# Kernel tuning notes

Measured on AMD Instinct MI355X. Metric: run time of the kernel, lower is better.

## Reference

```python
"""One inference step (DEPTH layers) of a hybrid chunk-causal streaming encoder.

Per layer: h = RMSNorm(x); ONE combined input projection h @ w_in whose columns are split among
  * head group A (Conformer convolution module, 512 channels): GLU -> causal depthwise conv (width 31)
    -> LayerNorm over channels -> swish
  * head group B (differential attention, 4 heads, q/k head dim 64 per map, value dim 128):
    softmax(q1 k1^T + bias) - lambda * softmax(q2 k2^T + bias) over the block-causal chunk mask,
    T5 relative-position bias (32 buckets, table shared by all layers), per-head RMSNorm * (1 - lambda_init)
  outputs concatenated over groups -> ONE output projection -> residual add;
then h2 = RMSNorm(x); PEER product-key single-neuron expert retrieval (16384 experts, 8 heads, top-16)
-> residual add. A final RMSNorm closes the trunk.

Inputs:
  x_prompt   (BATCH, SEQ, D_MODEL)            first SEQ frames of BATCH new streams (positions 0..SEQ-1)
  x_sample   (DEC_BATCH, DEC_SEQ, D_MODEL)    next frames of DEC_BATCH running streams (positions PAST_LEN..)
  cache_k    (DEPTH, DEC_BATCH, PAST_LEN, N_HEADS, 2, HEAD_DIM)  cached k1/k2 rows
  cache_v    (DEPTH, DEC_BATCH, PAST_LEN, N_HEADS, V_DIM)        cached value rows
  state_conv (DEPTH, DEC_BATCH, CONV_WIDTH-1, C_CONV)            last GLU outputs feeding the depthwise conv
  + weights.
Returns the tuple
  (y_prompt  (BATCH, SEQ, D_MODEL),
   y_sample  (DEC_BATCH, DEC_SEQ, D_MODEL),
   k_prompt  (DEPTH, BATCH, SEQ, N_HEADS, 2, HEAD_DIM),
   v_prompt  (DEPTH, BATCH, SEQ, N_HEADS, V_DIM),
   conv_prompt (DEPTH, BATCH, CONV_WIDTH-1, C_CONV),
   k_sample  (DEPTH, DEC_BATCH, DEC_SEQ, N_HEADS, 2, HEAD_DIM),
   v_sample  (DEPTH, DEC_BATCH, DEC_SEQ, N_HEADS, V_DIM),
   conv_sample (DEPTH, DEC_BATCH, CONV_WIDTH-1, C_CONV)).
"""
import math
import jax, jax.numpy as jnp
from jax import lax

D_MODEL = 1024
BATCH = 16
SEQ = 2048
DEPTH = 1
DEC_BATCH = 8
DEC_SEQ = 64
PAST_LEN = 2048

CHUNK = 64
D_MIX = D_MODEL
C_CONV = D_MIX // 2
CONV_WIDTH = 31
N_HEADS = 4
HEAD_DIM = (D_MIX - C_CONV) // (2 * N_HEADS)
V_DIM = 2 * HEAD_DIM
QK_WIDTH = N_HEADS * 2 * HEAD_DIM
ATTN_WIDTH = N_HEADS * V_DIM
D_IN = 2 * C_CONV + 2 * QK_WIDTH + ATTN_WIDTH
N_BUCKETS = 32
MAX_DISTANCE = 128
Q_BLOCK = 128
N_KEYS = 128
N_EXPERTS = N_KEYS * N_KEYS
R_HEADS = 8
TOPK = 16
D_QUERY = 256
D_HALF = D_QUERY // 2
PEER_BLOCK = 128
EPS = 1e-6
NEG = -1e30


def _lambda_init(layer):
    return 0.8 - 0.6 * math.exp(-0.3 * layer)


def _rmsnorm(x, g):
    xf = x.astype(jnp.float32)
    y = xf * lax.rsqrt(jnp.mean(xf * xf, axis=-1, keepdims=True) + EPS)
    return (y * g.astype(jnp.float32)).astype(x.dtype)


def _rel_bucket(rel):
    nb = N_BUCKETS // 2
    max_exact = nb // 2
    ret = jnp.where(rel > 0, nb, 0)
    n = jnp.abs(rel)
    nf = jnp.maximum(n, 1).astype(jnp.float32)
    large = max_exact + (jnp.log(nf / max_exact) / math.log(MAX_DISTANCE / max_exact)
                         * (nb - max_exact)).astype(jnp.int32)
    large = jnp.minimum(large, nb - 1)
    return ret + jnp.where(n < max_exact, n, large)


def _project(x, g_mix, w_in):
    B, S, _ = x.shape
    z = _rmsnorm(x, g_mix) @ w_in
    glu_in, q, k, v = jnp.split(z, [2 * C_CONV, 2 * C_CONV + QK_WIDTH, 2 * C_CONV + 2 * QK_WIDTH], axis=-1)
    a = glu_in[..., :C_CONV] * jax.nn.sigmoid(glu_in[..., C_CONV:])
    q = q.reshape(B, S, N_HEADS, 2, HEAD_DIM)
    k = k.reshape(B, S, N_HEADS, 2, HEAD_DIM)
    v = v.reshape(B, S, N_HEADS, V_DIM)
    return a, q, k, v


def _conv_branch(a, left, conv_w, conv_b, ln_g, ln_b):
    padded = jnp.concatenate([left, a], axis=1)
    y = lax.conv_general_dilated(padded, conv_w[:, None, :], window_strides=(1,), padding='VALID',
                                 dimension_numbers=('NWC', 'WIO', 'NWC'), feature_group_count=C_CONV)
    yf = (y + conv_b).astype(jnp.float32)
    mu = jnp.mean(yf, axis=-1, keepdims=True)
    var = jnp.mean((yf - mu) ** 2, axis=-1, keepdims=True)
    yn = (yf - mu) * lax.rsqrt(var + EPS) * ln_g.astype(jnp.float32) + ln_b.astype(jnp.float32)
    return jax.nn.silu(yn).astype(a.dtype), padded[:, -(CONV_WIDTH - 1):]


def _diff_attn(q, k, v, q_pos, k_pos, rel_bias, lam):
    logits = jnp.einsum('bqhmd,bkhmd->bhmqk', q, k).astype(jnp.float32) * (HEAD_DIM ** -0.5)
    bias = jnp.moveaxis(rel_bias[_rel_bucket(k_pos[None, :] - q_pos[:, None])].astype(jnp.float32), -1, 0)
    logits = logits + bias[None, :, None]
    mask = (k_pos[None, :] // CHUNK) <= (q_pos[:, None] // CHUNK)
    p = jax.nn.softmax(jnp.where(mask, logits, NEG), axis=-1)
    attn = p[:, :, 0] - lam * p[:, :, 1]
    return jnp.einsum('bhqk,bkhe->bqhe', attn.astype(v.dtype), v)


def _subln(o, g, lambda_init):
    of = o.astype(jnp.float32)
    y = of * lax.rsqrt(jnp.mean(of * of, axis=-1, keepdims=True) + EPS) * g.astype(jnp.float32)
    y = y * (1.0 - lambda_init)
    B, S = o.shape[:2]
    return y.reshape(B, S, ATTN_WIDTH).astype(o.dtype)


def _peer(h, w_query, sub_keys, peer_u, peer_v):
    B, S, D = h.shape
    T = B * S
    n_blk = -(-T // PEER_BLOCK)
    flat = jnp.pad(h.reshape(T, D), ((0, n_blk * PEER_BLOCK - T), (0, 0))).reshape(n_blk, PEER_BLOCK, D)

    def one_block(xb):
        q = (xb @ w_query).reshape(PEER_BLOCK, R_HEADS, 2, D_HALF)
        s = jnp.einsum('trpd,rpnd->trpn', q, sub_keys).astype(jnp.float32)
        s_top, i_top = lax.top_k(s, TOPK)
        cand = s_top[:, :, 0, :, None] + s_top[:, :, 1, None, :]
        cand_idx = i_top[:, :, 0, :, None] * N_KEYS + i_top[:, :, 1, None, :]
        best, pos = lax.top_k(cand.reshape(PEER_BLOCK, R_HEADS, TOPK * TOPK), TOPK)
        idx = jnp.take_along_axis(cand_idx.reshape(PEER_BLOCK, R_HEADS, TOPK * TOPK), pos, axis=-1)
        gate = jax.nn.softmax(best, axis=-1)
        act = jax.nn.gelu(jnp.einsum('trkd,td->trk', peer_u[idx], xb).astype(jnp.float32), approximate=False)
        coef = (gate * act).astype(xb.dtype)
        return jnp.einsum('trk,trkd->td', coef, peer_v[idx])

    out = lax.map(one_block, flat)
    return out.reshape(n_blk * PEER_BLOCK, D)[:T].reshape(B, S, D)


def setup_inputs(seed: int = 0) -> dict:
    key = jax.random.key(seed)
    ks = jax.random.split(key, 24)
    nrm = lambda k, shape, s: jax.random.normal(k, shape, jnp.float32) * s
    return {
        "x_prompt": nrm(ks[0], (BATCH, SEQ, D_MODEL), 1.0),
        "x_sample": nrm(ks[1], (DEC_BATCH, DEC_SEQ, D_MODEL), 1.0),
        "cache_k": nrm(ks[2], (DEPTH, DEC_BATCH, PAST_LEN, N_HEADS, 2, HEAD_DIM), 1.0),
        "cache_v": nrm(ks[3], (DEPTH, DEC_BATCH, PAST_LEN, N_HEADS, V_DIM), 1.0),
        "state_conv": nrm(ks[4], (DEPTH, DEC_BATCH, CONV_WIDTH - 1, C_CONV), 0.5),
        "g_mix": 1.0 + nrm(ks[5], (DEPTH, D_MODEL), 0.02),
        "w_in": nrm(ks[6], (DEPTH, D_MODEL, D_IN), D_MODEL ** -0.5),
        "conv_w": nrm(ks[7], (DEPTH, CONV_WIDTH, C_CONV), CONV_WIDTH ** -0.5),
        "conv_b": nrm(ks[8], (DEPTH, C_CONV), 0.02),
        "conv_ln_g": 1.0 + nrm(ks[9], (DEPTH, C_CONV), 0.02),
        "conv_ln_b": nrm(ks[10], (DEPTH, C_CONV), 0.02),
        "lambda_q1": nrm(ks[11], (DEPTH, HEAD_DIM), 0.1),
        "lambda_k1": nrm(ks[12], (DEPTH, HEAD_DIM), 0.1),
        "lambda_q2": nrm(ks[13], (DEPTH, HEAD_DIM), 0.1),
        "lambda_k2": nrm(ks[14], (DEPTH, HEAD_DIM), 0.1),
        "subln_g": 1.0 + nrm(ks[15], (DEPTH, V_DIM), 0.02),
        "rel_bias": nrm(ks[16], (N_BUCKETS, N_HEADS), 0.5),
        "w_out": nrm(ks[17], (DEPTH, D_MIX, D_MODEL), D_MIX ** -0.5),
        "g_ffn": 1.0 + nrm(ks[18], (DEPTH, D_MODEL), 0.02),
        "w_query": nrm(ks[19], (DEPTH, D_MODEL, R_HEADS * D_QUERY), D_MODEL ** -0.5),
        "sub_keys": nrm(ks[20], (DEPTH, R_HEADS, 2, N_KEYS, D_HALF), D_HALF ** -0.5),
        "peer_u": nrm(ks[21], (DEPTH, N_EXPERTS, D_MODEL), D_MODEL ** -0.5),
        "peer_v": nrm(ks[22], (DEPTH, N_EXPERTS, D_MODEL), 0.25),
        "g_final": 1.0 + nrm(ks[23], (D_MODEL,), 0.02),
    }


def reference(x_prompt, x_sample, cache_k, cache_v, state_conv, g_mix, w_in, conv_w, conv_b,
              conv_ln_g, conv_ln_b, lambda_q1, lambda_k1, lambda_q2, lambda_k2, subln_g, rel_bias,
              w_out, g_ffn, w_query, sub_keys, peer_u, peer_v, g_final):
    B, S, _ = x_prompt.shape
    Bd, Sd, _ = x_sample.shape
    past = cache_k.shape[2]
    pos_p = jnp.arange(S, dtype=jnp.int32)
    pos_s = past + jnp.arange(Sd, dtype=jnp.int32)
    pos_all = jnp.arange(past + Sd, dtype=jnp.int32)

    xp, xs = x_prompt, x_sample
    kp_l, vp_l, cp_l, ks_l, vs_l, cs_l = [], [], [], [], [], []
    for l in range(DEPTH):
        lam_init = _lambda_init(l)
        lam = (jnp.exp(jnp.sum(lambda_q1[l].astype(jnp.float32) * lambda_k1[l].astype(jnp.float32)))
               - jnp.exp(jnp.sum(lambda_q2[l].astype(jnp.float32) * lambda_k2[l].astype(jnp.float32)))
               + lam_init)

        a_p, q_p, k_p, v_p = _project(xp, g_mix[l], w_in[l])
        zero_left = jnp.zeros((B, CONV_WIDTH - 1, C_CONV), a_p.dtype)
        conv_p, tail_p = _conv_branch(a_p, zero_left, conv_w[l], conv_b[l], conv_ln_g[l], conv_ln_b[l])
        outs = []
        for start in range(0, S, Q_BLOCK):
            stop = start + Q_BLOCK
            outs.append(_diff_attn(q_p[:, start:stop], k_p[:, :stop], v_p[:, :stop],
                                   pos_p[start:stop], pos_p[:stop], rel_bias, lam))
        att_p = _subln(jnp.concatenate(outs, axis=1), subln_g[l], lam_init)
        xp = xp + jnp.concatenate([conv_p, att_p], axis=-1) @ w_out[l]
        xp = xp + _peer(_rmsnorm(xp, g_ffn[l]), w_query[l], sub_keys[l], peer_u[l], peer_v[l])

        a_s, q_s, k_s, v_s = _project(xs, g_mix[l], w_in[l])
        conv_s, tail_s = _conv_branch(a_s, state_conv[l], conv_w[l], conv_b[l], conv_ln_g[l], conv_ln_b[l])
        keys = jnp.concatenate([cache_k[l], k_s], axis=1)
        vals = jnp.concatenate([cache_v[l], v_s], axis=1)
        att_s = _subln(_diff_attn(q_s, keys, vals, pos_s, pos_all, rel_bias, lam), subln_g[l], lam_init)
        xs = xs + jnp.concatenate([conv_s, att_s], axis=-1) @ w_out[l]
        xs = xs + _peer(_rmsnorm(xs, g_ffn[l]), w_query[l], sub_keys[l], peer_u[l], peer_v[l])

        kp_l.append(k_p); vp_l.append(v_p); cp_l.append(tail_p)
        ks_l.append(k_s); vs_l.append(v_s); cs_l.append(tail_s)

    y_prompt = _rmsnorm(xp, g_final)
    y_sample = _rmsnorm(xs, g_final)
    return (y_prompt, y_sample, jnp.stack(kp_l), jnp.stack(vp_l), jnp.stack(cp_l),
            jnp.stack(ks_l), jnp.stack(vs_l), jnp.stack(cs_l))
```

## Files before the change

kernel.hip:

```cpp
#include <hip/hip_runtime.h>
#include <hip/hip_cooperative_groups.h>
#include <cstdio>
#include <cstdint>
#include <cmath>
namespace cg = cooperative_groups;
#define CE_(a, b) do { const float t_ = fmaxf(a, b); b = fminf(a, b); a = t_; } while (0)
#define SORT16_DESC(V, O) do { CE_(V[(O)+0], V[(O)+1]); CE_(V[(O)+2], V[(O)+3]); CE_(V[(O)+0], V[(O)+2]); CE_(V[(O)+1], V[(O)+3]); CE_(V[(O)+1], V[(O)+2]); CE_(V[(O)+4], V[(O)+5]); CE_(V[(O)+6], V[(O)+7]); CE_(V[(O)+4], V[(O)+6]); CE_(V[(O)+5], V[(O)+7]); CE_(V[(O)+5], V[(O)+6]); CE_(V[(O)+0], V[(O)+4]); CE_(V[(O)+2], V[(O)+6]); CE_(V[(O)+2], V[(O)+4]); CE_(V[(O)+1], V[(O)+5]); CE_(V[(O)+3], V[(O)+7]); CE_(V[(O)+3], V[(O)+5]); CE_(V[(O)+1], V[(O)+2]); CE_(V[(O)+3], V[(O)+4]); CE_(V[(O)+5], V[(O)+6]); CE_(V[(O)+8], V[(O)+9]); CE_(V[(O)+10], V[(O)+11]); CE_(V[(O)+8], V[(O)+10]); CE_(V[(O)+9], V[(O)+11]); CE_(V[(O)+9], V[(O)+10]); CE_(V[(O)+12], V[(O)+13]); CE_(V[(O)+14], V[(O)+15]); CE_(V[(O)+12], V[(O)+14]); CE_(V[(O)+13], V[(O)+15]); CE_(V[(O)+13], V[(O)+14]); CE_(V[(O)+8], V[(O)+12]); CE_(V[(O)+10], V[(O)+14]); CE_(V[(O)+10], V[(O)+12]); CE_(V[(O)+9], V[(O)+13]); CE_(V[(O)+11], V[(O)+15]); CE_(V[(O)+11], V[(O)+13]); CE_(V[(O)+9], V[(O)+10]); CE_(V[(O)+11], V[(O)+12]); CE_(V[(O)+13], V[(O)+14]); CE_(V[(O)+0], V[(O)+8]); CE_(V[(O)+4], V[(O)+12]); CE_(V[(O)+4], V[(O)+8]); CE_(V[(O)+2], V[(O)+10]); CE_(V[(O)+6], V[(O)+14]); CE_(V[(O)+6], V[(O)+10]); CE_(V[(O)+2], V[(O)+4]); CE_(V[(O)+6], V[(O)+8]); CE_(V[(O)+10], V[(O)+12]); CE_(V[(O)+1], V[(O)+9]); CE_(V[(O)+5], V[(O)+13]); CE_(V[(O)+5], V[(O)+9]); CE_(V[(O)+3], V[(O)+11]); CE_(V[(O)+7], V[(O)+15]); CE_(V[(O)+7], V[(O)+11]); CE_(V[(O)+3], V[(O)+5]); CE_(V[(O)+7], V[(O)+9]); CE_(V[(O)+11], V[(O)+13]); CE_(V[(O)+1], V[(O)+2]); CE_(V[(O)+3], V[(O)+4]); CE_(V[(O)+5], V[(O)+6]); CE_(V[(O)+7], V[(O)+8]); CE_(V[(O)+9], V[(O)+10]); CE_(V[(O)+11], V[(O)+12]); CE_(V[(O)+13], V[(O)+14]); } while (0)
#define BITONIC16_DESC(V, O) do { CE_(V[(O)+0], V[(O)+8]); CE_(V[(O)+1], V[(O)+9]); CE_(V[(O)+2], V[(O)+10]); CE_(V[(O)+3], V[(O)+11]); CE_(V[(O)+4], V[(O)+12]); CE_(V[(O)+5], V[(O)+13]); CE_(V[(O)+6], V[(O)+14]); CE_(V[(O)+7], V[(O)+15]); CE_(V[(O)+0], V[(O)+4]); CE_(V[(O)+1], V[(O)+5]); CE_(V[(O)+2], V[(O)+6]); CE_(V[(O)+3], V[(O)+7]); CE_(V[(O)+8], V[(O)+12]); CE_(V[(O)+9], V[(O)+13]); CE_(V[(O)+10], V[(O)+14]); CE_(V[(O)+11], V[(O)+15]); CE_(V[(O)+0], V[(O)+2]); CE_(V[(O)+1], V[(O)+3]); CE_(V[(O)+4], V[(O)+6]); CE_(V[(O)+5], V[(O)+7]); CE_(V[(O)+8], V[(O)+10]); CE_(V[(O)+9], V[(O)+11]); CE_(V[(O)+12], V[(O)+14]); CE_(V[(O)+13], V[(O)+15]); CE_(V[(O)+0], V[(O)+1]); CE_(V[(O)+2], V[(O)+3]); CE_(V[(O)+4], V[(O)+5]); CE_(V[(O)+6], V[(O)+7]); CE_(V[(O)+8], V[(O)+9]); CE_(V[(O)+10], V[(O)+11]); CE_(V[(O)+12], V[(O)+13]); CE_(V[(O)+14], V[(O)+15]); } while (0)
namespace pg8 {
#define PG8_LAS __attribute__((address_space(3)))
typedef unsigned short bf16_t;
typedef short bf16x8 __attribute__((ext_vector_type(8)));
typedef float f32x4 __attribute__((ext_vector_type(4)));
typedef unsigned u32x4 __attribute__((ext_vector_type(4)));
constexpr int BM = 256, BK = 64, HALF = 128, HTB = HALF * BK * 2  , STAGE_BYTES = 8 * HTB, NXCD = 8, WGM = 8;

__host__ __device__ __forceinline__ int lds_byte(int r, int c) { const int st = (r >> 4) * 2 + (c >> 5), rr = r & 15, cc = c & 31, ob = rr * 64 + cc * 2; return st * 1024 + (ob ^ (((ob >> 9) & 1) << 5)); }
__host__ __device__ __forceinline__ void stage_rc(int b, int& R, int& C) { const int st = b / 1024, sb = b % 1024, swz = sb ^ (((sb >> 9) & 1) << 5); R = (st >> 1) * 16 + swz / 64; C = (st & 1) * 32 + (swz % 64) / 2; }
__host__ __device__ __forceinline__ int perm32(int rho) { const int n = rho >> 4, i = rho & 15; return 8 * (i >> 2) + 4 * n + (i & 3); }

struct Unit { int pm, pn; };
struct Gemm { const bf16_t* A; const bf16_t* Bt; int M, N, K; };

struct StaticOrder {
// ... 448 lines not shown
    for (int o = 1; o < 64; o <<= 1) am = fmaxf(am, __shfl_xor(am, o));
    const float sc = am > 0.f ? am * (1.f / 448.f) : 1.f, inv = 1.f / sc;
#pragma unroll
    for (int j = 0; j < 4; ++j) {
        const int eb = 256 * j + 4 * lane;
        int w = __builtin_amdgcn_cvt_pk_fp8_f32(v[j][0] * inv, v[j][1] * inv, 0, false);
        w = __builtin_amdgcn_cvt_pk_fp8_f32(v[j][2] * inv, v[j][3] * inv, w, true);
        if (SLICED) *(int*)(dst_base + ((size_t)(eb >> 7) * 16384 + row) * 128 + (eb & 127)) = w;
        else *(int*)(dst_base + (size_t)row * DM + 16 * ((eb & 511) >> 3) + (eb & 7) + (eb >= 512 ? 8 : 0)) = w;
    }
    if (lane == 0) *scale_out = sc;
}

__device__ __forceinline__ void phase0(const Params& p, LAS unsigned char* lds, int tid, int lane, int wave) {
    const int gw = blockIdx.x * 8 + wave, NGW = gridDim.x * 8;
    LAS float* scr = (LAS float*)(lds + wave * 16384);
    bf16_t* WINT = (bf16_t*)(p.ws + WS_WINT);
    constexpr int I_IN = 16 * (DIN / 32);
    for (int it = gw; it < I_IN; it += NGW) transpose_item<true>(p.in[6], 1024, DIN, WINT, scr, it, lane);
    bf16_t* H = (bf16_t*)(p.ws + WS_H);
    for (int m = gw; m < NT; m += NGW) {
        const float* xr = m < NP ? p.in[0] + (size_t)m * DM : p.in[1] + (size_t)(m - NP) * DM;
        rms_row_bf16(xr, p.in[5], H + (size_t)m * DM, lane);
    }
}
__device__ __forceinline__ void prep_late(const Params& p, LAS unsigned char* lds, int tid, int lane, int wave, int rank, int nparts) {
    const int gw = rank * 8 + wave, NGW = nparts * 8;
    LAS float* scr = (LAS float*)(lds + wave * 16384);
    const size_t gt = (size_t)rank * 512 + tid, ngt = (size_t)nparts * 512;
    cvt_cache(p.in[2], (bf16_t*)(p.ws + WS_KS), gt, ngt);
    cvt_cache(p.in[3], (bf16_t*)(p.ws + WS_VS), gt, ngt);
    bf16_t* WOUTT = (bf16_t*)(p.ws + WS_WOUTT); bf16_t* WQT = (bf16_t*)(p.ws + WS_WQT);
    constexpr int I_OUT = 16 * (1024 / 32), I_Q = 16 * (2048 / 32);
    for (int it = gw; it < I_OUT + I_Q; it += NGW) {
        if (it < I_OUT) transpose_item<false>(p.in[17], 1024, 1024, WOUTT, scr, it, lane);
        else transpose_item<false>(p.in[19], 1024, 2048, WQT, scr, it - I_OUT, lane);
    }
    cvt_stream(p.in[20], (bf16_t*)(p.ws + WS_SK), (size_t)16 * 128 * 128 / 8, gt, ngt);
    for (int r = gw; r < 2 * 16384; r += NGW) {
        const int tb = r >> 14, e = r & 16383;
        if (tb) cvt_row_fp8<true>(p.in[22] + (size_t)e * DM, p.ws + WS_PV8, e, (float*)(p.ws + WS_SCV) + e, lane);
        else cvt_row_fp8<true>(p.in[21] + (size_t)e * DM, p.ws + WS_PU8, e, (float*)(p.ws + WS_SCU) + e, lane);
    }
}

namespace att {
constexpr int KPITCH = 272, VPITCH = 320;
constexpr int L_KV = 0, KV_BYTES = 64 * KPITCH + 64 * VPITCH  , L_X = 0  , L_BIAS = BIAS_OFF, L_CA = 0  , L_CW = 94 * 1024  ;
static_assert(4 * 4096 * 4 <= 2 * KV_BYTES && 2 * KV_BYTES <= L_CW && L_CW + 31 * 1024 <= RING_BYTES, "attention LDS map");

__device__ __forceinline__ int rel_bucket(int rel) {
    const int ret = rel > 0 ? 16 : 0; const int n = rel < 0 ? -rel : rel; int v;
    if (n < 8) v = n; else if (n < 12) v = 8; else if (n < 16) v = 9; else if (n < 23) v = 10; else if (n < 32) v = 11;
    else if (n < 46) v = 12; else if (n < 64) v = 13; else if (n < 91) v = 14; else v = 15;
    return ret + v;
}
typedef short v4i16_t __attribute__((ext_vector_type(4)));
__device__ __forceinline__ s16x4 vtr(const LAS unsigned char* p) { return __builtin_bit_cast(s16x4, __builtin_amdgcn_ds_read_tr16_b64_v4i16((LAS v4i16_t*)p)); }
__device__ __forceinline__ f32x16 mfma32(bf16x8 a, bf16x8 b, f32x16 c) { return __builtin_amdgcn_mfma_f32_32x32x16_bf16(a, b, c, 0, 0, 0); }

__device__ __forceinline__ void attn_unit(const Params& p, LAS unsigned char* lds, int kind, int bb, int h, int qblk, float lam, int tid, int lane, int wid) {
    const bf16_t* Q = (const bf16_t*)(p.ws + WS_Q);
    const bf16_t* Kb = kind == 0 ? (const bf16_t*)(p.ws + WS_KP) + (size_t)bb * 2048 * 512 + h * 128 : (const bf16_t*)(p.ws + WS_KS) + (size_t)bb * SKV * 512 + h * 128;
    const bf16_t* Vb = kind == 0 ? (const bf16_t*)(p.ws + WS_VP) + (size_t)bb * 2048 * 512 + h * 128 : (const bf16_t*)(p.ws + WS_VS) + (size_t)bb * SKV * 512 + h * 128;
    bf16_t* MIX = (bf16_t*)(p.ws + WS_MIX);
    const int qrow0 = kind == 0 ? bb * 2048 + qblk * 128 : NP + bb * 64;
    const int qpos0 = kind == 0 ? qblk * 128 : 2048;
    const int ntiles = kind == 0 ? 2 * qblk + 2 : 33;
    const int rg = wid & 3, map = wid >> 2, r32 = lane & 31, hi = lane >> 5;
    const bool active = kind == 0 ? true : (rg < 2);
    const int cw = kind == 0 ? 2 * qblk + (rg >> 1) : 32;
    const int qw0 = qpos0 + 32 * rg;
    const int qabs = qw0 + r32;

    bf16x8 qf[4];
    if (active) {
        const bf16_t* qp = Q + (size_t)(qrow0 + 32 * rg + r32) * 512 + h * 128 + map * 64 + 8 * hi;
#pragma unroll
        for (int s = 0; s < 4; ++s) qf[s] = *(const bf16x8*)(qp + 16 * s);
    } else {
#pragma unroll
        for (int s = 0; s < 4; ++s) qf[s] = (bf16x8){0, 0, 0, 0, 0, 0, 0, 0};
    }
    float m = -1e30f, l = 0.f;
    f32x16 o[4];
#pragma unroll
    for (int mt = 0; mt < 4; ++mt)
#pragma unroll
        for (int r = 0; r < 16; ++r) o[mt][r] = 0.f;

    const int srow0 = tid >> 4, sch = tid & 15;
    const LAS float* btab = (const LAS float*)(lds + L_BIAS) + h * 320;
    const float biasfar = btab[0];
    const int vlane = (4 * hi + ((lane & 15) >> 2)) * VPITCH + (16 * ((lane >> 4) & 1) + 4 * (lane & 3)) * 2;
    u32x4 kA[2], vA[2], kB[2], vB[2];
#define ATT_LOAD(KR, VR, T) do { _Pragma("unroll") for (int i_ = 0; i_ < 2; ++i_) { const size_t off_ = (size_t)((T) * 64 + srow0 + 32 * i_) * 512 + sch * 8; KR[i_] = *(const u32x4*)(Kb + off_); VR[i_] = *(const u32x4*)(Vb + off_); } } while (0)
#define ATT_STORE(KR, VR, BUF) do { _Pragma("unroll") for (int i_ = 0; i_ < 2; ++i_) { \
        *(LAS u32x4*)(lds + L_KV + (BUF) * KV_BYTES + (srow0 + 32 * i_) * KPITCH + sch * 16) = KR[i_]; \
        *(LAS u32x4*)(lds + L_KV + (BUF) * KV_BYTES + 64 * KPITCH + (srow0 + 32 * i_) * VPITCH + sch * 16) = VR[i_]; } } while (0)
    auto compute = [&](int t, int buf) {
        const LAS unsigned char* kbuf = lds + L_KV + buf * KV_BYTES;
        const LAS unsigned char* vbuf = kbuf + 64 * KPITCH;
        f32x16 p0, p1;
        const int kabs0 = t * 64;
        if (kabs0 + 63 - qw0 > -128) {
            const LAS float* bt = btab + (kabs0 - qabs + 256 + 4 * hi);
#pragma unroll
            for (int r = 0; r < 16; ++r) { p0[r] = bt[(r & 3) + 8 * (r >> 2)]; p1[r] = bt[32 + (r & 3) + 8 * (r >> 2)]; }
        } else {
#pragma unroll
            for (int r = 0; r < 16; ++r) { p0[r] = biasfar; p1[r] = biasfar; }
        }
        const LAS unsigned char* kb = kbuf + r32 * KPITCH + (map * 8 + hi) * 16;
#pragma unroll
        for (int s = 0; s < 4; ++s) {
            const bf16x8 a0 = *(const LAS bf16x8*)(kb + s * 32), a1 = *(const LAS bf16x8*)(kb + 32 * KPITCH + s * 32);
            p0 = mfma32(a0, qf[s], p0); p1 = mfma32(a1, qf[s], p1);
        }
        __builtin_amdgcn_sched_barrier(0);
        float mx = fmaxf(p0[0], p1[0]);
#pragma unroll
        for (int r = 1; r < 16; ++r) mx = fmaxf(mx, fmaxf(p0[r], p1[r]));
        mx = fmaxf(mx, __shfl_xor(mx, 32));
        const float mn = fmaxf(m, mx);
        const float alpha = __builtin_amdgcn_exp2f(m - mn);
        m = mn;
        float rs = 0.f;
#pragma unroll
        for (int r = 0; r < 16; ++r) { p0[r] = __builtin_amdgcn_exp2f(p0[r] - mn); p1[r] = __builtin_amdgcn_exp2f(p1[r] - mn); rs += p0[r] + p1[r]; }
        l = l * alpha + rs;
#pragma unroll
        for (int mt = 0; mt < 4; ++mt)
#pragma unroll
            for (int r = 0; r < 16; ++r) o[mt][r] *= alpha;
        __builtin_amdgcn_sched_barrier(0);
#pragma unroll
        for (int t2 = 0; t2 < 2; ++t2)
#pragma unroll
            for (int s = 0; s < 2; ++s) {
                u32x4 bw;
                if (t2 == 0) { bw.x = cvtpk(p0[8 * s + 0], p0[8 * s + 1]); bw.y = cvtpk(p0[8 * s + 2], p0[8 * s + 3]); bw.z = cvtpk(p0[8 * s + 4], p0[8 * s + 5]); bw.w = cvtpk(p0[8 * s + 6], p0[8 * s + 7]); }
                else { bw.x = cvtpk(p1[8 * s + 0], p1[8 * s + 1]); bw.y = cvtpk(p1[8 * s + 2], p1[8 * s + 3]); bw.z = cvtpk(p1[8 * s + 4], p1[8 * s + 5]); bw.w = cvtpk(p1[8 * s + 6], p1[8 * s + 7]); }
                const bf16x8 B = __builtin_bit_cast(bf16x8, bw);
                const LAS unsigned char* vb = vbuf + vlane + (32 * t2 + 16 * s) * VPITCH;
#pragma unroll
                for (int mt = 0; mt < 4; ++mt) {
                    const s16x4 lo = vtr(vb + mt * 64), hi8 = vtr(vb + mt * 64 + 8 * VPITCH);
                    const bf16x8 A = (bf16x8){lo[0], lo[1], lo[2], lo[3], hi8[0], hi8[1], hi8[2], hi8[3]};
                    o[mt] = mfma32(A, B, o[mt]);
                }
            }
    };
    ATT_LOAD(kA, vA, 0);
    if (ntiles > 1) ATT_LOAD(kB, vB, 1);
    ATT_STORE(kA, vA, 0);
    if (ntiles > 2) ATT_LOAD(kA, vA, 2);
    __syncthreads();
    for (int t = 0; t < ntiles; t += 2) {
        if (t + 1 < ntiles) { ATT_STORE(kB, vB, 1); if (t + 3 < ntiles) ATT_LOAD(kB, vB, t + 3); }
        if (active && t <= cw) compute(t, 0);
        __syncthreads();
        if (t + 1 >= ntiles) break;
        if (t + 2 < ntiles) { ATT_STORE(kA, vA, 0); if (t + 4 < ntiles) ATT_LOAD(kA, vA, t + 4); }
        if (active && t + 1 <= cw) compute(t + 1, 1);
        __syncthreads();
    }
#undef ATT_LOAD
#undef ATT_STORE
    l += __shfl_xor(l, 32);
    const float inv = 1.f / l;
    LAS float* X = (LAS float*)(lds + L_X) + rg * 4096;
    if (active && map == 1) {
        const float sc = -lam * inv;
#pragma unroll
        for (int mt = 0; mt < 4; ++mt)
#pragma unroll
            for (int r = 0; r < 16; ++r) X[(mt * 16 + r) * 64 + lane] = o[mt][r] * sc;
    }
    __syncthreads();
    if (active && map == 0) {
        float ss = 0.f;
#pragma unroll
        for (int mt = 0; mt < 4; ++mt)
#pragma unroll
            for (int r = 0; r < 16; ++r) { const float v = o[mt][r] * inv + X[(mt * 16 + r) * 64 + lane]; o[mt][r] = v; ss += v * v; }
        ss += __shfl_xor(ss, 32);
        const float rsn = 0.8f / sqrtf(ss * (1.f / 128.f) + EPS);
        bf16_t* orow = MIX + (size_t)(qrow0 + 32 * rg + r32) * 1024 + 512 + h * 128;
        const float* sg = p.in[15];
#pragma unroll
        for (int mt = 0; mt < 4; ++mt)
#pragma unroll
            for (int g4 = 0; g4 < 4; ++g4) {
                const int e = 32 * mt + 8 * g4 + 4 * hi;
                const f32x4 gg = *(const f32x4*)(sg + e);
                u32x2 w; w.x = cvtpk(o[mt][4 * g4 + 0] * rsn * gg[0], o[mt][4 * g4 + 1] * rsn * gg[1]); w.y = cvtpk(o[mt][4 * g4 + 2] * rsn * gg[2], o[mt][4 * g4 + 3] * rsn * gg[3]);
                *(u32x2*)(orow + e) = w;
            }
    }
    __syncthreads();
}

__device__ __forceinline__ void unpack8(const u32x4 w, float (&f)[8]) { f[0] = bflo(w.x); f[1] = bfhi(w.x); f[2] = bflo(w.y); f[3] = bfhi(w.y); f[4] = bflo(w.z); f[5] = bfhi(w.z); f[6] = bflo(w.w); f[7] = bfhi(w.w); }
__device__ __forceinline__ void conv_unit(const Params& p, LAS unsigned char* lds, int cu, int tid, int lane, int wid) {
    const bf16_t* A = (const bf16_t*)(p.ws + WS_A);
    bf16_t* MIX = (bf16_t*)(p.ws + WS_MIX);
    const float* cb = p.in[8]; const float* lg = p.in[9]; const float* lb = p.in[10]; const float* st = p.in[4];
    const int row0 = cu * 64;
    const bool isp = row0 < NP;
    const int s0 = isp ? (row0 & 2047) : 0, rbase = row0 - s0, bd = isp ? 0 : ((row0 - NP) >> 6);
    for (int c = tid; c < 94 * 64; c += 512) {
        const int rr = c >> 6, ch = c & 63, sp = s0 - 30 + rr;
        u32x4 v = (u32x4){0u, 0u, 0u, 0u};
        if (sp >= 0) v = *(const u32x4*)(A + (size_t)(rbase + sp) * 512 + ch * 8);
        else if (!isp) { const float* sr = st + ((size_t)bd * 30 + (30 + sp)) * 512 + ch * 8; const f32x4 a0 = *(const f32x4*)sr, a1 = *(const f32x4*)(sr + 4);
            v.x = cvtpk(a0[0], a0[1]); v.y = cvtpk(a0[2], a0[3]); v.z = cvtpk(a1[0], a1[1]); v.w = cvtpk(a1[2], a1[3]); }
        *(LAS u32x4*)(lds + L_CA + rr * 1024 + ch * 16) = v;
    }
    __syncthreads();
    const int c0 = lane * 8;
    float bias8[8], g8[8], b8[8];
    { const f32x4 x0 = *(const f32x4*)(cb + c0), x1 = *(const f32x4*)(cb + c0 + 4), y0 = *(const f32x4*)(lg + c0), y1 = *(const f32x4*)(lg + c0 + 4), z0 = *(const f32x4*)(lb + c0), z1 = *(const f32x4*)(lb + c0 + 4);
#pragma unroll
      for (int q = 0; q < 4; ++q) { bias8[q] = x0[q]; bias8[4 + q] = x1[q]; g8[q] = y0[q]; g8[4 + q] = y1[q]; b8[q] = z0[q]; b8[4 + q] = z1[q]; } }
    for (int grp = 0; grp < 2; ++grp) {
        const int t0 = wid * 8 + grp * 4;
        float acc[4][8];
#pragma unroll
        for (int q = 0; q < 4; ++q)
#pragma unroll
            for (int c = 0; c < 8; ++c) acc[q][c] = bias8[c];
        const LAS unsigned char* ap = lds + L_CA + t0 * 1024 + lane * 16;
        const LAS unsigned char* wp = lds + L_CW + lane * 16;
#pragma unroll 1
        for (int j = 0; j < 31; ++j) {
            float w[8]; unpack8(*(const LAS u32x4*)(wp + j * 1024), w);
#pragma unroll
            for (int q = 0; q < 4; ++q) {
                float a[8]; unpack8(*(const LAS u32x4*)(ap + (j + q) * 1024), a);
#pragma unroll
                for (int c = 0; c < 8; ++c) acc[q][c] += w[c] * a[c];
            }
        }
#pragma unroll
        for (int q = 0; q < 4; ++q) {
            float sm = 0.f;
#pragma unroll
            for (int c = 0; c < 8; ++c) sm += acc[q][c];
            const float mu = wave_total(sm) * (1.f / 512.f);
            float sv = 0.f;
#pragma unroll
            for (int c = 0; c < 8; ++c) { acc[q][c] -= mu; sv += acc[q][c] * acc[q][c]; }
            const float rstd = 1.f / sqrtf(wave_total(sv) * (1.f / 512.f) + EPS);
            float y[8];
#pragma unroll
            for (int c = 0; c < 8; ++c) { y[c] = acc[q][c] * rstd * g8[c] + b8[c]; y[c] = y[c] / (1.f + __expf(-y[c])); }
            u32x4 w; w.x = cvtpk(y[0], y[1]); w.y = cvtpk(y[2], y[3]); w.z = cvtpk(y[4], y[5]); w.w = cvtpk(y[6], y[7]);
            *(u32x4*)(MIX + (size_t)(row0 + t0 + q) * 1024 + c0) = w;
        }
    }
}

constexpr int N_SAMPLE_UNITS = 32, N_PROMPT_UNITS = 1024, N_CONV_UNITS = NT / 64, N_UNITS = N_SAMPLE_UNITS + N_PROMPT_UNITS + N_CONV_UNITS;

__device__ __forceinline__ void phase2(const Params& p, LAS unsigned char* lds, int tid, int lane, int wid, int cidx, int mode) {
    LAS float* bt = (LAS float*)(lds + L_BIAS);
    for (int e = tid; e < 4 * 320; e += 512) { const int hh = e / 320, rel = (e % 320) - 256; bt[e] = p.in[16][rel_bucket(rel) * 4 + hh] * LOG2E; }
    for (int c = tid; c < 31 * 64; c += 512) {
        const float* wr = p.in[7] + (size_t)c * 8; const f32x4 a0 = *(const f32x4*)wr, a1 = *(const f32x4*)(wr + 4);
        u32x4 v; v.x = cvtpk(a0[0], a0[1]); v.y = cvtpk(a0[2], a0[3]); v.z = cvtpk(a1[0], a1[1]); v.w = cvtpk(a1[2], a1[3]);
        *(LAS u32x4*)(lds + L_CW + c * 16) = v;
    }
    const float d1 = wave_sum(p.in[11][lane] * p.in[12][lane]), d2 = wave_sum(p.in[13][lane] * p.in[14][lane]);
    const float lam = expf(d1) - expf(d2) + 0.2f;
    unsigned* ctr = (unsigned*)(p.ws + WS_CTL) + 64 * cidx;
    volatile LAS unsigned* sw = (volatile LAS unsigned*)(lds + MISC_OFF);
    __syncthreads();
    for (;;) {
        __syncthreads();
        if (tid == 0) sw[0] = atomicAdd(ctr, 1u);
        __syncthreads();
        const int u = (int)sw[0];
        if (u >= N_UNITS) break;
        if (mode == 1 && u >= N_SAMPLE_UNITS + N_PROMPT_UNITS) continue;
        if (mode == 2 && u < N_SAMPLE_UNITS + N_PROMPT_UNITS) continue;
        int tid_ = tid; asm volatile("" : "+v"(tid_));
        if (u < N_SAMPLE_UNITS + N_PROMPT_UNITS) {
            const int v = u - N_SAMPLE_UNITS; const int bh = v & 63; const bool smp = u < N_SAMPLE_UNITS;
            attn_unit(p, lds, smp ? 1 : 0, smp ? (u >> 2) : (bh >> 2), smp ? (u & 3) : (bh & 3), smp ? 0 : 15 - (v >> 6), lam, tid_, tid_ & 63, wid);
        } else conv_unit(p, lds, u - N_SAMPLE_UNITS - N_PROMPT_UNITS, tid_, tid_ & 63, wid);
    }
}
}

__device__ __forceinline__ void phase3b(const Params& p, int lane, int wave) {
    const int gw = blockIdx.x * 8 + wave, NGW = gridDim.x * 8;
    bf16_t* H2 = (bf16_t*)(p.ws + WS_H2);
    for (int m = gw; m < NT; m += NGW) rms_row_bf16(p.out + (size_t)m * DM, p.in[18], H2 + (size_t)m * DM, lane);
}

constexpr int P4B_KPITCH = 272, P4B_K_BYTES = 128 * P4B_KPITCH, P4B_Q_BYTES = 32 * P4B_KPITCH;
static_assert(P4B_K_BYTES + 8 * P4B_Q_BYTES <= RING_BYTES, "P4b LDS map");
__device__ __forceinline__ void phase4b(const Params& p, LAS unsigned char* lds, int tid, int lane, int wave) {
    const bf16_t* QP = (const bf16_t*)(p.ws + WS_QP); const bf16_t* SK = (const bf16_t*)(p.ws + WS_SK);
    float* TK = (float*)(p.ws + WS_TK);
    const int r32 = lane & 31, hi = lane >> 5;
    const int G = gridDim.x;
    for (int rp = blockIdx.x & 15; rp < 16; rp += (G < 16 ? G : 16)) {
        const int nbr = (G - rp + 15) >> 4, member = (int)blockIdx.x >> 4;
        __syncthreads();
        for (int c = tid; c < 128 * 16; c += 512) { const int row = c >> 4, ch = c & 15; *(LAS u32x4*)(lds + row * P4B_KPITCH + ch * 16) = *(const u32x4*)(SK + ((size_t)rp * 128 + row) * 128 + ch * 8); }
        __syncthreads();
        LAS unsigned char* qs = lds + P4B_K_BYTES + wave * P4B_Q_BYTES;
        for (int tg = member * 8 + wave; tg < NT / 32; tg += nbr * 8) {
            const int t0 = tg * 32;
#pragma unroll
            for (int i = 0; i < 8; ++i) { const int row = 4 * i + (lane >> 4), ch = lane & 15; *(LAS u32x4*)(qs + row * P4B_KPITCH + ch * 16) = *(const u32x4*)(QP + (size_t)(t0 + row) * 2048 + rp * 128 + ch * 8); }
            bf16x8 qf[8];
#pragma unroll
            for (int s = 0; s < 8; ++s) qf[s] = *(const LAS bf16x8*)(qs + r32 * P4B_KPITCH + (2 * s + hi) * 16);
            float v[64];
#pragma unroll
            for (int mt = 0; mt < 4; ++mt) {
                f32x16 S;
#pragma unroll
                for (int r = 0; r < 16; ++r) S[r] = 0.f;
                const LAS unsigned char* kp = lds + (32 * mt + r32) * P4B_KPITCH + hi * 16;
#pragma unroll
                for (int s = 0; s < 8; ++s) S = att::mfma32(*(const LAS bf16x8*)(kp + s * 32), qf[s], S);
#pragma unroll
                for (int r = 0; r < 16; ++r) { const int n = 32 * mt + (r & 3) + 8 * (r >> 2) + 4 * hi; v[mt * 16 + r] = __uint_as_float((__float_as_uint(S[r]) & ~127u) | (unsigned)(127 - n)); }
            }
            SORT16_DESC(v, 0); SORT16_DESC(v, 16); SORT16_DESC(v, 32); SORT16_DESC(v, 48);
#pragma unroll
            for (int i = 0; i < 16; ++i) { v[i] = fmaxf(v[i], v[31 - i]); v[32 + i] = fmaxf(v[32 + i], v[63 - i]); }
            BITONIC16_DESC(v, 0); BITONIC16_DESC(v, 32);
#pragma unroll
            for (int i = 0; i < 16; ++i) v[i] = fmaxf(v[i], v[47 - i]);
            BITONIC16_DESC(v, 0);
            float w[16];
#pragma unroll
            for (int i = 0; i < 16; ++i) w[i] = fmaxf(v[i], __shfl_xor(v[15 - i], 32));
            BITONIC16_DESC(w, 0);
            if (hi == 0) {
                f32x4* dst = (f32x4*)(TK + ((size_t)(t0 + r32) * 16 + rp) * 16);
#pragma unroll
                for (int q = 0; q < 4; ++q) dst[q] = (f32x4){w[4 * q], w[4 * q + 1], w[4 * q + 2], w[4 * q + 3]};
            }
        }
    }
}

__device__ __forceinline__ void phase5a(const Params& p, int tid) {
    const float* TK = (const float*)(p.ws + WS_TK);
    int* IDX = (int*)(p.ws + WS_IDX); float* GATE = (float*)(p.ws + WS_GATE);
    const float NEG_INF = -__builtin_huge_valf();
    for (int item = blockIdx.x * 512 + tid; item < NT * 8; item += gridDim.x * 512) {
        const int tok = item >> 3, r = item & 7;
        const f32x4* pa = (const f32x4*)(TK + ((size_t)tok * 16 + 2 * r) * 16);
        float a[16], b[16]; int ia[16], ib[16];
#pragma unroll
        for (int q = 0; q < 4; ++q) { const f32x4 x = pa[q], y = pa[4 + q];
#pragma unroll
            for (int j = 0; j < 4; ++j) { a[4 * q + j] = x[j]; b[4 * q + j] = y[j]; } }
#pragma unroll
        for (int i = 0; i < 16; ++i) { const unsigned ua = __float_as_uint(a[i]), ub = __float_as_uint(b[i]); ia[i] = 127 - (int)(ua & 127u); ib[i] = 127 - (int)(ub & 127u); a[i] = __uint_as_float(ua & ~127u); b[i] = __uint_as_float(ub & ~127u); }
        float cv[50]; int cid[50];
        {
            int c = 0;
#pragma unroll
            for (int i = 0; i < 16; ++i)
#pragma unroll
                for (int j = 0; j < 16; ++j)
                    if ((i + 1) * (j + 1) <= 16) { const float s = a[i] + b[j]; cv[c] = __uint_as_float((__float_as_uint(s) & ~63u) | (unsigned)(63 - c)); cid[c] = ia[i] * 128 + ib[j]; ++c; }
        }
// ... 117 lines not shown
            const float cs_ = CF[i >> 2][i & 3]; const f32x2 c2 = (f32x2){cs_, cs_}; \
            acc[0] = __builtin_elementwise_fma(__builtin_amdgcn_cvt_pk_f32_fp8(Q[i].x, false), c2, acc[0]); \
            acc[1] = __builtin_elementwise_fma(__builtin_amdgcn_cvt_pk_f32_fp8(Q[i].x, true), c2, acc[1]); \
            acc[2] = __builtin_elementwise_fma(__builtin_amdgcn_cvt_pk_f32_fp8(Q[i].y, false), c2, acc[2]); \
            acc[3] = __builtin_elementwise_fma(__builtin_amdgcn_cvt_pk_f32_fp8(Q[i].y, true), c2, acc[3]); \
            acc[4] = __builtin_elementwise_fma(__builtin_amdgcn_cvt_pk_f32_fp8(Q[i].z, false), c2, acc[4]); \
            acc[5] = __builtin_elementwise_fma(__builtin_amdgcn_cvt_pk_f32_fp8(Q[i].z, true), c2, acc[5]); \
            acc[6] = __builtin_elementwise_fma(__builtin_amdgcn_cvt_pk_f32_fp8(Q[i].w, false), c2, acc[6]); \
            acc[7] = __builtin_elementwise_fma(__builtin_amdgcn_cvt_pk_f32_fp8(Q[i].w, true), c2, acc[7]); } \
        _Pragma("unroll") for (int j = 0; j < 8; ++j) { red[g * 136 + (2 * j) * 8 + sub] = acc[j].x; red[g * 136 + (2 * j + 1) * 8 + sub] = acc[j].y; } \
        float s1 = X0, s2_ = X1; \
        _Pragma("unroll") for (int gg = 0; gg < 8; ++gg) { s1 += red[gg * 136 + lane]; s2_ += red[gg * 136 + 64 + lane]; } \
        { float* xr_ = p.out + (size_t)(T) * DM + 128 * x; xr_[c1] = s1; xr_[c1 + 8] = s2_; } } while (0)
    int tok = gwx;
    P5V_LOADIDX(tok);
    P5V_ISSUE(qA, cfA, xA0, xA1, tok);
    P5V_LOADIDX(tok + nwx);
    for (; tok < NT; tok += 2 * nwx) {
        P5V_ISSUE(qB, cfB, xB0, xB1, tok + nwx);
        P5V_LOADIDX(tok + 2 * nwx);
        P5V_COMPUTE(qA, cfA, xA0, xA1, tok);
        if (tok + nwx >= NT) break;
        P5V_ISSUE(qA, cfA, xA0, xA1, tok + 2 * nwx);
        P5V_LOADIDX(tok + 3 * nwx);
        P5V_COMPUTE(qB, cfB, xB0, xB1, tok + nwx);
    }
#undef P5V_LOADIDX
#undef P5V_ISSUE
#undef P5V_COMPUTE
}

__device__ __forceinline__ void phase6(const Params& p, int lane, int wave) {
    const int gw = blockIdx.x * 8 + wave, NGW = gridDim.x * 8;
    const f32x4* gr = (const f32x4*)p.in[23] + lane;
    for (int m = gw; m < NT; m += NGW) {
        f32x4* xr = (f32x4*)(p.out + (size_t)m * DM) + lane;
        f32x4 v[4]; float s = 0.f;
#pragma unroll
        for (int j = 0; j < 4; ++j) { v[j] = xr[64 * j]; s += (v[j][0] * v[j][0] + v[j][1] * v[j][1]) + (v[j][2] * v[j][2] + v[j][3] * v[j][3]); }
        const float rstd = 1.f / sqrtf(wave_total(s) * (1.f / DM) + EPS);
#pragma unroll
        for (int j = 0; j < 4; ++j) xr[64 * j] = v[j] * rstd * gr[64 * j];
    }
}

__global__ void __launch_bounds__(512, 2) fwd_megakernel(Params p) {
    extern __shared__ __attribute__((aligned(16))) unsigned char lds_raw[];
    LAS unsigned char* lds = (LAS unsigned char*)lds_raw;
    cg::grid_group grid = cg::this_grid();
    const int tid = threadIdx.x, lane = tid & 63, wave = __builtin_amdgcn_readfirstlane(tid >> 6);
    const int G = gridDim.x;
    volatile LAS unsigned* MISC = (volatile LAS unsigned*)(lds + MISC_OFF);
    if (tid < 32) MISC[tid] = 0u;
    __syncthreads();
    XcdBarrier bar = xcd_barrier_post((unsigned*)(p.ws + WS_CTL) + 4096, MISC + 8);
#define GSYNC() xcd_barrier(bar)

#ifndef RPT_MASK
#define RPT_MASK 0
#endif
#if RPT_MASK
#define RPT(bit) for (int rpt_ = 0; rpt_ < (((RPT_MASK) >> (bit)) & 1) + 1; ++rpt_)
#else
#define RPT(bit) if (constexpr int rpt_ = 0; true)
#endif
    RPT(0) { phase0(p, lds, tid, lane, wave); grid.sync(); }
    RPT(1) {
        pg8::Gemm g{(const bf16_t*)(p.ws + WS_H), (const bf16_t*)(p.ws + WS_WINT), NT, DIN, 1024};
        pg8::StaticOrder S; S.init(NT, DIN, G, (int)blockIdx.x);
        pg8::EpiProj E{(bf16_t*)(p.ws + WS_A), (bf16_t*)(p.ws + WS_Q), (bf16_t*)(p.ws + WS_KP), (bf16_t*)(p.ws + WS_VP), (bf16_t*)(p.ws + WS_KS), (bf16_t*)(p.ws + WS_VS), p.out};
        pg8::gemm_phase<pg8::EpiProj, pg8::StaticOrder, true, true>(lds, g, S, E);
        {
            const int nwg = (NT / 256) * (DIN / 256), rem = nwg % G, c = (int)blockIdx.x;
            if (rem == 0) prep_late(p, lds, tid, lane, wave, c, G);
            else if (c >= rem) prep_late(p, lds, tid, lane, wave, c - rem, G - rem);
        }
        GSYNC();
    }
    #ifndef P2MODE
#define P2MODE 0
#endif
    RPT(2) { att::phase2(p, lds, tid, lane, wave, rpt_, (((RPT_MASK) >> 2) & 1) && rpt_ == 0 ? P2MODE : 0); GSYNC(); }
    RPT(3) {
        pg8::Gemm g{(const bf16_t*)(p.ws + WS_MIX), (const bf16_t*)(p.ws + WS_WOUTT), NT, 1024, 1024};
        pg8::StaticOrder S; S.init(NT, 1024, G, (int)blockIdx.x);
        pg8::EpiRes E{p.in[0], p.in[1], p.out};
        pg8::gemm_phase<pg8::EpiRes, pg8::StaticOrder, true, true>(lds, g, S, E);
        GSYNC();
    }
    RPT(4) { phase3b(p, lane, wave); GSYNC(); }
    RPT(5) {
        pg8::Gemm g{(const bf16_t*)(p.ws + WS_H2), (const bf16_t*)(p.ws + WS_WQT), NT, 2048, 1024};
        pg8::StaticOrder S; S.init(NT, 2048, G, (int)blockIdx.x);
        pg8::EpiBf16<0> E{(bf16_t*)(p.ws + WS_QP), 2048, nullptr, 0, 0, 1.f};
        pg8::gemm_phase<pg8::EpiBf16<0>, pg8::StaticOrder, true, true>(lds, g, S, E);
        GSYNC();
    }
    RPT(6) { phase4b(p, lds, tid, lane, wave); GSYNC(); }
    RPT(7) { phase5a(p, tid); GSYNC(); }
    RPT(8) { phase5u(p, lds, lane, wave); GSYNC(); }
    phase5c(p, tid);
    GSYNC();
    phase5v(p, lds, lane, wave);
    GSYNC();
    phase6(p, lane, wave);
}

extern "C" void kernel_launch(void* const* d_in, const int* in_sizes, int n_in, void* d_out, int out_size, void* d_ws, size_t ws_size, hipStream_t stream) {
    static int grid = 0;
    if (grid == 0) {
        if (n_in != 24 || out_size != (int)OUT_TOTAL || ws_size < WS_END) { fprintf(stderr, "kernel_launch: unexpected shapes: n_in %d out %d ws %zu (need %zu)\n", n_in, out_size, ws_size, (size_t)WS_END); grid = -1; return; }
        int dev = 0, cus = 0, per_cu = 0;
        (void)hipGetDevice(&dev);
        (void)hipDeviceGetAttribute(&cus, hipDeviceAttributeMultiprocessorCount, dev);
        if (hipFuncSetAttribute((const void*)fwd_megakernel, hipFuncAttributeMaxDynamicSharedMemorySize, LDS_BYTES) != hipSuccess) { fprintf(stderr, "kernel_launch: hipFuncSetAttribute failed\n"); grid = -1; return; }
        if (hipOccupancyMaxActiveBlocksPerMultiprocessor(&per_cu, (const void*)fwd_megakernel, 512, LDS_BYTES) != hipSuccess || per_cu < 1) { fprintf(stderr, "kernel_launch: occupancy query gave %d\n", per_cu); per_cu = 1; }
        (void)hipGetLastError();
        grid = cus * 1;
        if (per_cu < 1) grid = -1;
    }
    if (grid < 0) return;
    (void)hipMemsetAsync((char*)d_ws + WS_CTL, 0, CTL_BYTES, stream);
    Params p{};
    for (int i = 0; i < 24; ++i) p.in[i] = (const float*)d_in[i];
    p.out = (float*)d_out; p.ws = (unsigned char*)d_ws;
    void* args[] = {&p};
    hipError_t e = hipLaunchCooperativeKernel((const void*)fwd_megakernel, dim3(grid), dim3(512), args, LDS_BYTES, stream);
    if (e != hipSuccess) fprintf(stderr, "cooperative launch failed: %s (grid %d)\n", hipGetErrorString(e), grid);
}
```

Baseline: 1.828 ms.

## Use lazy max rescaling in attention softmax and split sample-row GEMM tails

The attention inner loop stops updating the running max on every tile. It shifts the bias table so the far-distance bias is zero, folds the current max into the MFMA accumulator init, and rescales only when any score exceeds a threshold. This removes the per-tile exp/alpha and output rescale work. Separately, the output-projection and PEER query GEMMs now cover only the prompt rows with the large tiled GEMM, and the 512 sample rows go to a small register-direct MFMA GEMM. This avoids padding waste in the big tile scheduler. The lazy rescale relies on scores staying in a bounded range, which risks precision if the threshold is exceeded rarely.

```diff
diff --git a/kernel.hip b/kernel.hip
--- a/kernel.hip
+++ b/kernel.hip
@@ -554,7 +554,10 @@
 #pragma unroll
         for (int s = 0; s < 4; ++s) qf[s] = (bf16x8){0, 0, 0, 0, 0, 0, 0, 0};
     }
-    float m = -1e30f, l = 0.f;
+    float m = 0.f, l = 0.f;
+    f32x16 negm;
+#pragma unroll
+    for (int r = 0; r < 16; ++r) negm[r] = 0.f;
     f32x16 o[4];
 #pragma unroll
     for (int mt = 0; mt < 4; ++mt)
@@ -563,7 +566,6 @@
 
     const int srow0 = tid >> 4, sch = tid & 15;
     const LAS float* btab = (const LAS float*)(lds + L_BIAS) + h * 320;
-    const float biasfar = btab[0];
     const int vlane = (4 * hi + ((lane & 15) >> 2)) * VPITCH + (16 * ((lane >> 4) & 1) + 4 * (lane & 3)) * 2;
     u32x4 kA[2], vA[2], kB[2], vB[2];
 #define ATT_LOAD(KR, VR, T) do { _Pragma("unroll") for (int i_ = 0; i_ < 2; ++i_) { const size_t off_ = (size_t)((T) * 64 + srow0 + 32 * i_) * 512 + sch * 8; KR[i_] = *(const u32x4*)(Kb + off_); VR[i_] = *(const u32x4*)(Vb + off_); } } while (0)
@@ -575,37 +577,41 @@
         const LAS unsigned char* vbuf = kbuf + 64 * KPITCH;
         f32x16 p0, p1;
         const int kabs0 = t * 64;
-        if (kabs0 + 63 - qw0 > -128) {
-            const LAS float* bt = btab + (kabs0 - qabs + 256 + 4 * hi);
-#pragma unroll
-            for (int r = 0; r < 16; ++r) { p0[r] = bt[(r & 3) + 8 * (r >> 2)]; p1[r] = bt[32 + (r & 3) + 8 * (r >> 2)]; }
-        } else {
-#pragma unroll
-            for (int r = 0; r < 16; ++r) { p0[r] = biasfar; p1[r] = biasfar; }
-        }
         const LAS unsigned char* kb = kbuf + r32 * KPITCH + (map * 8 + hi) * 16;
-#pragma unroll
-        for (int s = 0; s < 4; ++s) {
+        {
+            const bf16x8 a0 = *(const LAS bf16x8*)(kb), a1 = *(const LAS bf16x8*)(kb + 32 * KPITCH);
+            if (kabs0 + 63 - qw0 > -128) {
+                const LAS float* bt = btab + (kabs0 - qabs + 256 + 4 * hi);
+#pragma unroll
+                for (int r = 0; r < 16; ++r) { p0[r] = bt[(r & 3) + 8 * (r >> 2)] - m; p1[r] = bt[32 + (r & 3) + 8 * (r >> 2)] - m; }
+                p0 = mfma32(a0, qf[0], p0); p1 = mfma32(a1, qf[0], p1);
+            } else { p0 = mfma32(a0, qf[0], negm); p1 = mfma32(a1, qf[0], negm); }
+        }
+#pragma unroll
+        for (int s = 1; s < 4; ++s) {
             const bf16x8 a0 = *(const LAS bf16x8*)(kb + s * 32), a1 = *(const LAS bf16x8*)(kb + 32 * KPITCH + s * 32);
             p0 = mfma32(a0, qf[s], p0); p1 = mfma32(a1, qf[s], p1);
         }
-        __builtin_amdgcn_sched_barrier(0);
         float mx = fmaxf(p0[0], p1[0]);
 #pragma unroll
         for (int r = 1; r < 16; ++r) mx = fmaxf(mx, fmaxf(p0[r], p1[r]));
-        mx = fmaxf(mx, __shfl_xor(mx, 32));
-        const float mn = fmaxf(m, mx);
-        const float alpha = __builtin_amdgcn_exp2f(m - mn);
-        m = mn;
+        { const auto rr = __builtin_amdgcn_permlane32_swap(__float_as_uint(mx), __float_as_uint(mx), false, false); mx = fmaxf(__uint_as_float(rr[0]), __uint_as_float(rr[1])); }
+        if (__any(mx > 8.f)) {
+            const float dl = fmaxf(mx, 0.f);
+            m += dl;
+            const float alpha = __builtin_amdgcn_exp2f(-dl);
+            l *= alpha;
+#pragma unroll
+            for (int r = 0; r < 16; ++r) { p0[r] -= dl; p1[r] -= dl; negm[r] = -m; }
+#pragma unroll
+            for (int mt = 0; mt < 4; ++mt)
+#pragma unroll
+                for (int r = 0; r < 16; ++r) o[mt][r] *= alpha;
+        }
         float rs = 0.f;
 #pragma unroll
-        for (int r = 0; r < 16; ++r) { p0[r] = __builtin_amdgcn_exp2f(p0[r] - mn); p1[r] = __builtin_amdgcn_exp2f(p1[r] - mn); rs += p0[r] + p1[r]; }
-        l = l * alpha + rs;
-#pragma unroll
-        for (int mt = 0; mt < 4; ++mt)
-#pragma unroll
-            for (int r = 0; r < 16; ++r) o[mt][r] *= alpha;
-        __builtin_amdgcn_sched_barrier(0);
+        for (int r = 0; r < 16; ++r) { p0[r] = __builtin_amdgcn_exp2f(p0[r]); p1[r] = __builtin_amdgcn_exp2f(p1[r]); rs += p0[r] + p1[r]; }
+        l += rs;
 #pragma unroll
         for (int t2 = 0; t2 < 2; ++t2)
 #pragma unroll
@@ -737,7 +743,7 @@
 
 __device__ __forceinline__ void phase2(const Params& p, LAS unsigned char* lds, int tid, int lane, int wid, int cidx, int mode) {
     LAS float* bt = (LAS float*)(lds + L_BIAS);
-    for (int e = tid; e < 4 * 320; e += 512) { const int hh = e / 320, rel = (e % 320) - 256; bt[e] = p.in[16][rel_bucket(rel) * 4 + hh] * LOG2E; }
+    for (int e = tid; e < 4 * 320; e += 512) { const int hh = e / 320, rel = (e % 320) - 256; bt[e] = (p.in[16][rel_bucket(rel) * 4 + hh] - p.in[16][15 * 4 + hh]) * LOG2E; }
     for (int c = tid; c < 31 * 64; c += 512) {
         const float* wr = p.in[7] + (size_t)c * 8; const f32x4 a0 = *(const f32x4*)wr, a1 = *(const f32x4*)(wr + 4);
         u32x4 v; v.x = cvtpk(a0[0], a0[1]); v.y = cvtpk(a0[2], a0[3]); v.z = cvtpk(a1[0], a1[1]); v.w = cvtpk(a1[2], a1[3]);
@@ -763,6 +769,34 @@
         } else conv_unit(p, lds, u - N_SAMPLE_UNITS - N_PROMPT_UNITS, tid_, tid_ & 63, wid);
     }
 }
+}
+
+template <class F> __device__ __forceinline__ void mini_gemm(const bf16_t* A, const bf16_t* Bt, int N, int lane, int wave, F epi) {
+    const int ntasks = 16 * (N / 64), G = gridDim.x;
+    const int fr = lane & 15, fq = lane >> 4;
+    for (int task = wave * G + (int)blockIdx.x; task < ntasks; task += 8 * G) {
+        const int rb = task & 15, cb = task >> 4;
+        pg8::f32x4 acc[2][4];
+#pragma unroll
+        for (int m = 0; m < 2; ++m)
+#pragma unroll
+            for (int n = 0; n < 4; ++n) acc[m][n] = (pg8::f32x4){0.f, 0.f, 0.f, 0.f};
+        const bf16_t* ap = A + (size_t)(rb * 32 + fr) * 1024 + 8 * fq;
+        const bf16_t* bp = Bt + (size_t)(cb * 64 + fr) * 1024 + 8 * fq;
+#pragma unroll 4
+        for (int k0 = 0; k0 < 1024; k0 += 32) {
+            const bf16x8 a0 = *(const bf16x8*)(ap + k0), a1 = *(const bf16x8*)(ap + 16 * 1024 + k0);
+            bf16x8 b[4];
+#pragma unroll
+            for (int n = 0; n < 4; ++n) b[n] = *(const bf16x8*)(bp + (size_t)n * 16 * 1024 + k0);
+#pragma unroll
+            for (int n = 0; n < 4; ++n) { acc[0][n] = __builtin_amdgcn_mfma_f32_16x16x32_bf16(b[n], a0, acc[0][n], 0, 0, 0); acc[1][n] = __builtin_amdgcn_mfma_f32_16x16x32_bf16(b[n], a1, acc[1][n], 0, 0, 0); }
+        }
+#pragma unroll
+        for (int m = 0; m < 2; ++m)
+#pragma unroll
+            for (int n = 0; n < 4; ++n) epi(rb * 32 + 16 * m + fr, cb * 64 + 16 * n + 4 * fq, acc[m][n]);
+    }
 }
 
 __device__ __forceinline__ void phase3b(const Params& p, int lane, int wave) {
@@ -1046,18 +1080,28 @@
 #endif
     RPT(2) { att::phase2(p, lds, tid, lane, wave, rpt_, (((RPT_MASK) >> 2) & 1) && rpt_ == 0 ? P2MODE : 0); GSYNC(); }
     RPT(3) {
-        pg8::Gemm g{(const bf16_t*)(p.ws + WS_MIX), (const bf16_t*)(p.ws + WS_WOUTT), NT, 1024, 1024};
-        pg8::StaticOrder S; S.init(NT, 1024, G, (int)blockIdx.x);
+        pg8::Gemm g{(const bf16_t*)(p.ws + WS_MIX), (const bf16_t*)(p.ws + WS_WOUTT), NP, 1024, 1024};
+        pg8::StaticOrder S; S.init(NP, 1024, G, (int)blockIdx.x);
         pg8::EpiRes E{p.in[0], p.in[1], p.out};
         pg8::gemm_phase<pg8::EpiRes, pg8::StaticOrder, true, true>(lds, g, S, E);
+        {
+            const float* xs = p.in[1]; float* xo = p.out + (size_t)NP * DM;
+            mini_gemm((const bf16_t*)(p.ws + WS_MIX) + (size_t)NP * DM, (const bf16_t*)(p.ws + WS_WOUTT), 1024, lane, wave,
+                      [=](int row, int col, pg8::f32x4 v) { *(pg8::f32x4*)(xo + (size_t)row * DM + col) = *(const pg8::f32x4*)(xs + (size_t)row * DM + col) + v; });
+        }
         GSYNC();
     }
     RPT(4) { phase3b(p, lane, wave); GSYNC(); }
     RPT(5) {
-        pg8::Gemm g{(const bf16_t*)(p.ws + WS_H2), (const bf16_t*)(p.ws + WS_WQT), NT, 2048, 1024};
-        pg8::StaticOrder S; S.init(NT, 2048, G, (int)blockIdx.x);
+        pg8::Gemm g{(const bf16_t*)(p.ws + WS_H2), (const bf16_t*)(p.ws + WS_WQT), NP, 2048, 1024};
+        pg8::StaticOrder S; S.init(NP, 2048, G, (int)blockIdx.x);
         pg8::EpiBf16<0> E{(bf16_t*)(p.ws + WS_QP), 2048, nullptr, 0, 0, 1.f};
         pg8::gemm_phase<pg8::EpiBf16<0>, pg8::StaticOrder, true, true>(lds, g, S, E);
+        {
+            bf16_t* qo = (bf16_t*)(p.ws + WS_QP) + (size_t)NP * 2048;
+            mini_gemm((const bf16_t*)(p.ws + WS_H2) + (size_t)NP * DM, (const bf16_t*)(p.ws + WS_WQT), 2048, lane, wave,
+                      [=](int row, int col, pg8::f32x4 v) { *(u32x2*)(qo + (size_t)row * 2048 + col) = pg8::pack4(v); });
+        }
         GSYNC();
     }
     RPT(6) { phase4b(p, lds, tid, lane, wave); GSYNC(); }
```

Measured after the change: 1.802 ms. About the same (-1.4%).
